# Kernel optimization log

Hardware: AMD Instinct MI355X
Metric: run time of the kernel (lower is better)

## Reference

```python
"""One layer of a bidirectional hybrid encoder (Griffin-style gated parallel branches), run on two request batches with shared weights.

Inputs:  x_prompt (BATCH, SEQ, D_MODEL), x_sample (DEC_BATCH, DEC_SEQ, D_MODEL), per-layer weights stacked on a leading DEPTH axis.
Outputs: (y_prompt (BATCH, SEQ, D_MODEL), y_sample (DEC_BATCH, DEC_SEQ, D_MODEL)).

Per layer: h = RMSNorm(x); one combined projection h @ w_in gives q/k/v for 3 dilated-window attention head groups
(LongNet-style, ALiBi bias, groups combined by softmax denominators), u/v for a chunked gMLP spatial-gating unit,
and two per-channel sigmoid gate logits. Each branch is projected to D_MODEL, gated, summed, then one output
projection and a residual add. Then RMSNorm -> squared-ReLU MLP -> residual add. Final RMSNorm.
"""
import jax, jax.numpy as jnp
from jax import lax
import numpy as np

D_MODEL = 1024
BATCH = 16
SEQ = 4096
DEPTH = 1
DEC_BATCH = 4
DEC_SEQ = 8192

HEAD_DIM = 64
HEADS_PER_GROUP = 8
ATTN_PATTERNS = ((128, 1), (512, 4), (2048, 16))
N_GROUPS = len(ATTN_PATTERNS)
N_ATTN_HEADS = N_GROUPS * HEADS_PER_GROUP
ATTN_WIDTH = N_ATTN_HEADS * HEAD_DIM
ATTN_OUT = HEADS_PER_GROUP * HEAD_DIM
SGU_WIDTH = D_MODEL
CHUNK = 128
SGU_GROUPS = 8
SGU_GROUP_DIM = SGU_WIDTH // SGU_GROUPS
D_FF = 4 * D_MODEL
IN_COLS = 3 * ATTN_WIDTH + 2 * SGU_WIDTH + 2 * D_MODEL
EPS = 1e-6
MASK_VALUE = -1e30


def rms_norm(x, g):
    xf = x.astype(jnp.float32)
    y = xf * lax.rsqrt(jnp.mean(xf * xf, axis=-1, keepdims=True) + EPS)
    return (y * g.astype(jnp.float32)).astype(x.dtype)


def alibi_slopes(n):
    return jnp.asarray(2.0 ** (-8.0 * np.arange(1, n + 1) / n), dtype=jnp.float32)


def dilated_window_attention(q, k, v, window, dilation, slopes):
    """Bidirectional dilated sliding-window attention with ALiBi.
    q, k, v: (B, S, H, hd); slopes: (H,).
    Query t attends to keys t + dilation * j, |j| <= window / (2 * dilation).
    Positions are regrouped by residue mod dilation, so each residue class is a
    plain banded window of radius n over a length-S/dilation subsequence.
    Returns normalised output (B,S,H,hd) f32, row max (B,S,H), softmax denominator (B,S,H)."""
    B, S, H, hd = q.shape
    d = dilation
    n = window // (2 * d)
    L = S // d
    nb = -(-L // n)
    Lp = nb * n

    def by_residue(t):
        return t.reshape(B, L, d, H, hd).transpose(0, 2, 1, 3, 4)

    qr, kr, vr = by_residue(q), by_residue(k), by_residue(v)
    qb = jnp.pad(qr, ((0, 0), (0, 0), (0, Lp - L), (0, 0), (0, 0))).reshape(B, d, nb, n, H, hd)
    kv_pad = ((0, 0), (0, 0), (n, Lp - L + n), (0, 0), (0, 0))

    def band(t):
        tb = jnp.pad(t, kv_pad).reshape(B, d, nb + 2, n, H, hd)
        return jnp.concatenate([tb[:, :, :nb], tb[:, :, 1:nb + 1], tb[:, :, 2:]], axis=3)

    kb, vb = band(kr), band(vr)
    s = jnp.einsum('bciqhe,bcikhe->bcihqk', qb, kb,
                   preferred_element_type=jnp.float32) * (hd ** -0.5)
    rel = jnp.arange(3 * n)[None, :] - n - jnp.arange(n)[:, None]
    m_k = jnp.arange(nb)[:, None] * n + jnp.arange(3 * n)[None, :] - n
    valid = (jnp.abs(rel) <= n)[None] & ((m_k >= 0) & (m_k < L))[:, None, :]
    dist = (d * jnp.abs(rel)).astype(jnp.float32)
    s = s - slopes[:, None, None] * dist[None]
    s = jnp.where(valid[None, None, :, None], s, MASK_VALUE)
    row_max = jnp.max(s, axis=-1)
    p = jnp.exp(s - row_max[..., None])
    denom = jnp.sum(p, axis=-1)
    o = jnp.einsum('bcihqk,bcikhe->bciqhe', p, vb.astype(jnp.float32))
    o = o / jnp.swapaxes(denom, -1, -2)[..., None]

    def from_residue(t):
        t = t.reshape((B, d, Lp) + t.shape[4:])[:, :, :L]
        t = jnp.moveaxis(t, 1, 2)
        return t.reshape((B, S) + t.shape[3:])

    return (from_residue(o),
            from_residue(jnp.swapaxes(row_max, -1, -2)),
            from_residue(jnp.swapaxes(denom, -1, -2)))


def attention_mixer(q, k, v):
    """q,k,v: (B,S,N_GROUPS,HEADS_PER_GROUP,HEAD_DIM). Head j of every group is combined
    with weights proportional to each group's softmax denominator -> (B,S,HEADS_PER_GROUP,HEAD_DIM)."""
    slopes = alibi_slopes(N_ATTN_HEADS).reshape(N_GROUPS, HEADS_PER_GROUP)
    outs, maxs, dens = [], [], []
    for g, (window, dilation) in enumerate(ATTN_PATTERNS):
        o, mx, dn = dilated_window_attention(q[:, :, g], k[:, :, g], v[:, :, g], window, dilation, slopes[g])
        outs.append(o); maxs.append(mx); dens.append(dn)
    outs = jnp.stack(outs)
    maxs = jnp.stack(maxs)
    dens = jnp.stack(dens)
    w = dens * jnp.exp(maxs - jnp.max(maxs, axis=0, keepdims=True))
    return jnp.sum(w[..., None] * outs, axis=0) / jnp.sum(w, axis=0)[..., None]


def spatial_gating(u, v, w_s, b_s, g_sgu):
    """gMLP spatial gating within chunks of CHUNK positions, full (bidirectional) W_s per channel group.
    u, v: (B,S,SGU_WIDTH); w_s: (SGU_GROUPS,CHUNK,CHUNK); b_s: (SGU_GROUPS,CHUNK)."""
    B, S, _ = u.shape
    v = rms_norm(v, g_sgu)
    vc = v.reshape(B, S // CHUNK, CHUNK, SGU_GROUPS, SGU_GROUP_DIM)
    mixed = jnp.einsum('gts,bcsge->bctge', w_s, vc) + b_s.T[None, None, :, :, None]
    return u * mixed.reshape(B, S, SGU_WIDTH)


def encoder_layer(x, g_mix, w_in, w_s, b_s, g_sgu, w_branch_a, w_branch_b, w_out, g_mlp, w_up, w_down):
    B, S, _ = x.shape
    h = rms_norm(x, g_mix)
    proj = h @ w_in
    cuts = np.cumsum([ATTN_WIDTH, ATTN_WIDTH, ATTN_WIDTH, 2 * SGU_WIDTH, D_MODEL]).tolist()
    q, k, v, z, ga, gb = jnp.split(proj, cuts, axis=-1)
    hshape = (B, S, N_GROUPS, HEADS_PER_GROUP, HEAD_DIM)
    attn = attention_mixer(q.reshape(hshape), k.reshape(hshape), v.reshape(hshape))
    attn = attn.reshape(B, S, ATTN_OUT).astype(x.dtype)
    z = jax.nn.gelu(z, approximate=False)
    u, vs = jnp.split(z, 2, axis=-1)
    sgu = spatial_gating(u, vs, w_s, b_s, g_sgu)
    merged = jax.nn.sigmoid(ga) * (attn @ w_branch_a) + jax.nn.sigmoid(gb) * (sgu @ w_branch_b)
    x = x + merged @ w_out
    h2 = rms_norm(x, g_mlp)
    x = x + jnp.square(jax.nn.relu(h2 @ w_up)) @ w_down
    return x


def encoder_forward(x, g_mix, w_in, w_s, b_s, g_sgu, w_branch_a, w_branch_b, w_out, g_mlp, w_up, w_down, g_final):
    for l in range(DEPTH):
        x = encoder_layer(x, g_mix[l], w_in[l], w_s[l], b_s[l], g_sgu[l], w_branch_a[l], w_branch_b[l],
                          w_out[l], g_mlp[l], w_up[l], w_down[l])
    return rms_norm(x, g_final)


def setup_inputs(seed: int = 0) -> dict:
    key = jax.random.key(seed)
    ks = jax.random.split(key, 16)
    f32 = jnp.float32

    def normal(k, shape, scale):
        return jax.random.normal(k, shape, f32) * scale

    return {
        "x_prompt": normal(ks[0], (BATCH, SEQ, D_MODEL), 1.0),
        "x_sample": normal(ks[1], (DEC_BATCH, DEC_SEQ, D_MODEL), 1.0),
        "g_mix": 1.0 + normal(ks[2], (DEPTH, D_MODEL), 0.02),
        "w_in": normal(ks[3], (DEPTH, D_MODEL, IN_COLS), D_MODEL ** -0.5),
        "w_s": normal(ks[4], (DEPTH, SGU_GROUPS, CHUNK, CHUNK), CHUNK ** -0.5),
        "b_s": 1.0 + normal(ks[5], (DEPTH, SGU_GROUPS, CHUNK), 0.02),
        "g_sgu": 1.0 + normal(ks[6], (DEPTH, SGU_WIDTH), 0.02),
        "w_branch_a": normal(ks[7], (DEPTH, ATTN_OUT, D_MODEL), ATTN_OUT ** -0.5),
        "w_branch_b": normal(ks[8], (DEPTH, SGU_WIDTH, D_MODEL), SGU_WIDTH ** -0.5),
        "w_out": normal(ks[9], (DEPTH, D_MODEL, D_MODEL), D_MODEL ** -0.5),
        "g_mlp": 1.0 + normal(ks[10], (DEPTH, D_MODEL), 0.02),
        "w_up": normal(ks[11], (DEPTH, D_MODEL, D_FF), D_MODEL ** -0.5),
        "w_down": normal(ks[12], (DEPTH, D_FF, D_MODEL), D_FF ** -0.5),
        "g_final": 1.0 + normal(ks[13], (D_MODEL,), 0.02),
    }


def reference(x_prompt, x_sample, g_mix, w_in, w_s, b_s, g_sgu, w_branch_a, w_branch_b, w_out,
              g_mlp, w_up, w_down, g_final):
    y_prompt = encoder_forward(x_prompt, g_mix, w_in, w_s, b_s, g_sgu, w_branch_a, w_branch_b, w_out,
                               g_mlp, w_up, w_down, g_final)
    y_sample = encoder_forward(x_sample, g_mix, w_in, w_s, b_s, g_sgu, w_branch_a, w_branch_b, w_out,
                               g_mlp, w_up, w_down, g_final)
    return (y_prompt, y_sample)
```

## Files before the change

kernel.hip:

```cpp
#include <hip/hip_runtime.h>
#include <hip/hip_cooperative_groups.h>
#include <cstdio>
#include <cstdint>
namespace cg = cooperative_groups;

#define LAS __attribute__((address_space(3)))
typedef unsigned short bf16_t;
typedef short bf16x8 __attribute__((ext_vector_type(8)));
typedef short s16x4 __attribute__((ext_vector_type(4)));
typedef float f32x4 __attribute__((ext_vector_type(4)));
typedef float f32x2 __attribute__((ext_vector_type(2)));
typedef unsigned u32x4 __attribute__((ext_vector_type(4)));
typedef unsigned u32x2 __attribute__((ext_vector_type(2)));

constexpr int DM = 1024, MC = 32768, NCHUNK = 3, M_ALL = MC * NCHUNK;
constexpr int IN_COLS = 8704, QKV_W = 4608, UV_W = 2048, GG_W = 2048, FF = 4096, AO = 512;
constexpr float EPS = 1e-6f;
constexpr float LOG2E = 1.4426950408889634f;

constexpr size_t MiB = 1u << 20;
constexpr size_t WS_CTL = 0, CTL_BYTES = 1536 * 1024;
constexpr size_t WS_BAR = 1536 * 1024, BAR_BYTES = 16384;
constexpr int LDS_MISC_OFF = 131072 + 512;
constexpr size_t OFF_RSQV = 0, OFF_RSQ1 = 512 * 1024, OFF_RSQ2 = 1024 * 1024, OFF_PCNT = 1408 * 1024;
constexpr size_t WS_RSX = 2 * MiB;
constexpr size_t WS_WIN = 4 * MiB, WS_WA = 22 * MiB, WS_WB = 24 * MiB, WS_WO = 26 * MiB, WS_WUP = 28 * MiB, WS_WDN = 36 * MiB;
constexpr size_t WS_H = 48 * MiB;
constexpr size_t WS_QKV = 112 * MiB;
constexpr size_t WS_UV = 400 * MiB;
constexpr size_t WS_GG = 528 * MiB;
constexpr size_t WS_PO = 656 * MiB;
constexpr size_t WS_PS = 720 * MiB;
constexpr size_t WS_ATTN = 724 * MiB;
constexpr size_t WS_SGU = 788 * MiB;
constexpr size_t WS_END = 852 * MiB;
constexpr size_t WS_T1 = WS_QKV;
constexpr size_t WS_MERGED = WS_QKV + 128 * MiB;
constexpr size_t WS_X1B = WS_QKV + 192 * MiB;
constexpr size_t WS_UP = WS_UV;

constexpr int LDS_BYTES = 147456;
#ifndef MK_MULTI
#define MK_MULTI 0
#endif
#ifndef EXP_SS
#define EXP_SS true
#endif
#ifndef EXP_GMODE
#define EXP_GMODE 2
#endif
#ifndef EXP_SKIP_MIX
#define EXP_SKIP_MIX 0
#endif

namespace pg8 {
constexpr int BM = 256, BK = 64, HALF = 128, HTB = HALF * BK * 2, STAGE_BYTES = 8 * HTB, NXCD = 8, WGM = 8;
__host__ __device__ __forceinline__ int lds_byte(int r, int c) { const int st = (r >> 4) * 2 + (c >> 5), rr = r & 15, cc = c & 31, ob = rr * 64 + cc * 2; return st * 1024 + (ob ^ (((ob >> 9) & 1) << 5)); }
__host__ __device__ __forceinline__ void stage_rc(int b, int& R, int& C) { const int st = b / 1024, sb = b % 1024, swz = sb ^ (((sb >> 9) & 1) << 5); R = (st >> 1) * 16 + swz / 64; C = (st & 1) * 32 + (swz % 64) / 2; }
// ... 24 lines not shown
    const f32x2 s = (v * v) * (-0.72134752044f);
    f32x2 e; e.x = __builtin_amdgcn_exp2f(s.x); e.y = __builtin_amdgcn_exp2f(s.y);
    const f32x2 m = v * (q * e), r = v - m;
    f32x2 o; o.x = v.x < 0.f ? m.x : r.x; o.y = v.y < 0.f ? m.y : r.y; return o;
}
__device__ __forceinline__ f32x4 gelu4(f32x4 v) { f32x2 a = gelu_pk((f32x2){v[0], v[1]}), b = gelu_pk((f32x2){v[2], v[3]}); return (f32x4){a.x, a.y, b.x, b.y}; }
__device__ __forceinline__ float sigm(float x) { return __builtin_amdgcn_rcpf(1.0f + __builtin_amdgcn_exp2f(-x * LOG2E)); }
__device__ __forceinline__ f32x4 sigm4(f32x4 v) { return (f32x4){sigm(v[0]), sigm(v[1]), sigm(v[2]), sigm(v[3])}; }
__device__ __forceinline__ u32x4 pack8(f32x4 v0, f32x4 v1) { u32x4 w; w.x = cvt_pk_bf16(v0[0], v0[1]); w.y = cvt_pk_bf16(v0[2], v0[3]); w.z = cvt_pk_bf16(v1[0], v1[1]); w.w = cvt_pk_bf16(v1[2], v1[3]); return w; }
__device__ __forceinline__ float bf_lo(unsigned w) { return __uint_as_float(w << 16); }
__device__ __forceinline__ float bf_hi(unsigned w) { return __uint_as_float(w & 0xffff0000u); }
__device__ __forceinline__ float dot4(f32x4 v) { return (v[0] * v[0] + v[1] * v[1]) + (v[2] * v[2] + v[3] * v[3]); }

struct EpiProj {
    static constexpr bool PERM = true, AFTER_DRAIN = false;
    bf16_t* qkv; bf16_t* uv; bf16_t* gg; float* rowsq;
    template <int MODE, bool SS>
    __device__ __forceinline__ void tile(const f32x4 (&acc)[2][2][4][2], bf16_t* base, int ld, int row0, int col0) const {
#pragma unroll
        for (int ai = 0; ai < 2; ++ai)
#pragma unroll
            for (int m = 0; m < 4; ++m) { const int row = row0 + ai * HALF + m * 16; bf16_t* rowp = base + (size_t)row * ld + col0; float ss = 0.f;
#pragma unroll
                for (int bj = 0; bj < 2; ++bj) { f32x4 v0 = acc[ai][bj][m][0], v1 = acc[ai][bj][m][1];
                    if (MODE == 1) { v0 = gelu4(v0); v1 = gelu4(v1); }
                    if (MODE == 2) { v0 = sigm4(v0); v1 = sigm4(v1); }
                    if (SS) ss += dot4(v0) + dot4(v1);
                    *(u32x4*)(rowp + bj * HALF) = pack8(v0, v1); }
                if (SS) { ss += __shfl_xor(ss, 16); ss += __shfl_xor(ss, 32); if ((threadIdx.x & 48) == 0) unsafeAtomicAdd(rowsq + row, ss); }
                asm volatile("" ::: "memory"); }
    }
    __device__ __forceinline__ void operator()(const f32x4 (&acc)[2][2][4][2], const Unit& u, int wr, int wc, int fr, int fq) const {
        const int pn = u.pn, row0 = u.pm * BM + wr * 64 + fr, cw = wc * 32 + 8 * fq;
        if (pn < 18) tile<0, false>(acc, qkv, QKV_W, row0, pn * 256 + cw);
        else if (pn < 22) tile<1, false>(acc, uv, UV_W, row0, (pn - 18) * 256 + cw);
        else if (pn < 26) tile<1, EXP_SS>(acc, uv, UV_W, row0, (pn - 18) * 256 + cw);
        else tile<EXP_GMODE, false>(acc, gg, GG_W, row0, (pn - 26) * 256 + cw);
    }
};
struct EpiM1 {
    static constexpr bool PERM = true, AFTER_DRAIN = false;
    const bf16_t* gate; bf16_t* t1;
    __device__ __forceinline__ void operator()(const f32x4 (&acc)[2][2][4][2], const Unit& u, int wr, int wc, int fr, int fq) const {
        const int row0 = u.pm * BM + wr * 64 + fr, col0 = u.pn * BM + wc * 32 + 8 * fq;
#pragma unroll
        for (int ai = 0; ai < 2; ++ai)
#pragma unroll
            for (int m = 0; m < 4; ++m) { const size_t row = row0 + ai * HALF + m * 16;
#pragma unroll
                for (int bj = 0; bj < 2; ++bj) { const u32x4 gw = *(const u32x4*)(gate + row * GG_W + col0 + bj * HALF);
                    f32x4 v0 = acc[ai][bj][m][0], v1 = acc[ai][bj][m][1];
                    v0 = v0 * (f32x4){bf_lo(gw.x), bf_hi(gw.x), bf_lo(gw.y), bf_hi(gw.y)}; v1 = v1 * (f32x4){bf_lo(gw.z), bf_hi(gw.z), bf_lo(gw.w), bf_hi(gw.w)};
                    *(u32x4*)(t1 + row * DM + col0 + bj * HALF) = pack8(v0, v1); }
                if (m & 1) asm volatile("" ::: "memory"); }
    }
};
struct EpiM2 {
    static constexpr bool PERM = true, AFTER_DRAIN = false;
    const bf16_t* gate; const bf16_t* t1; bf16_t* merged;
    __device__ __forceinline__ void operator()(const f32x4 (&acc)[2][2][4][2], const Unit& u, int wr, int wc, int fr, int fq) const {
        const int row0 = u.pm * BM + wr * 64 + fr, col0 = u.pn * BM + wc * 32 + 8 * fq;
#pragma unroll
        for (int ai = 0; ai < 2; ++ai)
#pragma unroll
            for (int m = 0; m < 4; ++m) { const size_t row = row0 + ai * HALF + m * 16;
#pragma unroll
                for (int bj = 0; bj < 2; ++bj) { const u32x4 gw = *(const u32x4*)(gate + row * GG_W + col0 + bj * HALF);
// ... 11 lines not shown
#pragma unroll
        for (int ai = 0; ai < 2; ++ai)
#pragma unroll
            for (int m = 0; m < 4; ++m) { const size_t row = row0 + ai * HALF + m * 16;
#pragma unroll
                for (int bj = 0; bj < 2; ++bj) { const u32x4 aw = *(const u32x4*)(gg + row * GG_W + col0 + bj * HALF), bw = *(const u32x4*)(gg + row * GG_W + 1024 + col0 + bj * HALF);
                    const f32x4 sa0 = (f32x4){bf_lo(aw.x), bf_hi(aw.x), bf_lo(aw.y), bf_hi(aw.y)}, sa1 = (f32x4){bf_lo(aw.z), bf_hi(aw.z), bf_lo(aw.w), bf_hi(aw.w)};
                    f32x4 sb0 = (f32x4){bf_lo(bw.x), bf_hi(bw.x), bf_lo(bw.y), bf_hi(bw.y)}, sb1 = (f32x4){bf_lo(bw.z), bf_hi(bw.z), bf_lo(bw.w), bf_hi(bw.w)};
                    const f32x4 tiny = (f32x4){1e-30f, 1e-30f, 1e-30f, 1e-30f};
                    sb0 = __builtin_elementwise_max(sb0, tiny); sb1 = __builtin_elementwise_max(sb1, tiny);
                    const f32x4 r0 = sa0 * (f32x4){__builtin_amdgcn_rcpf(sb0[0]), __builtin_amdgcn_rcpf(sb0[1]), __builtin_amdgcn_rcpf(sb0[2]), __builtin_amdgcn_rcpf(sb0[3])};
                    const f32x4 r1 = sa1 * (f32x4){__builtin_amdgcn_rcpf(sb1[0]), __builtin_amdgcn_rcpf(sb1[1]), __builtin_amdgcn_rcpf(sb1[2]), __builtin_amdgcn_rcpf(sb1[3])};
                    acc[ai][bj][m][0] *= r0; acc[ai][bj][m][1] *= r1; }
                if (m & 1) asm volatile("" ::: "memory"); }
    }
};
struct EpiMerge {
    const bf16_t* gg; bf16_t* merged;
    __device__ __forceinline__ void operator()(f32x4 (&acc)[2][2][4][2], const Unit& u, int wr, int wc, int fr, int fq) const {
        const int row0 = u.pm * BM + wr * 64 + fr, col0 = u.pn * BM + wc * 32 + 8 * fq;
#pragma unroll
        for (int ai = 0; ai < 2; ++ai)
#pragma unroll
            for (int m = 0; m < 4; ++m) { const size_t row = row0 + ai * HALF + m * 16;
#pragma unroll
                for (int bj = 0; bj < 2; ++bj) { const u32x4 bw = *(const u32x4*)(gg + row * GG_W + 1024 + col0 + bj * HALF);
                    const f32x4 v0 = acc[ai][bj][m][0] * (f32x4){bf_lo(bw.x), bf_hi(bw.x), bf_lo(bw.y), bf_hi(bw.y)}, v1 = acc[ai][bj][m][1] * (f32x4){bf_lo(bw.z), bf_hi(bw.z), bf_lo(bw.w), bf_hi(bw.w)};
                    *(u32x4*)(merged + row * DM + col0 + bj * HALF) = pack8(v0, v1); }
                if (m & 1) asm volatile("" ::: "memory"); }
    }
};
template <bool WB16> struct EpiRes {
    static constexpr bool PERM = true, AFTER_DRAIN = false;
    const bf16_t* hi; const float* rsx; float* xo; bf16_t* xb; float* rowsq;
    __device__ __forceinline__ void operator()(const f32x4 (&acc)[2][2][4][2], const Unit& u, int wr, int wc, int fr, int fq) const {
        const int row0 = u.pm * BM + wr * 64 + fr, col0 = u.pn * BM + wc * 32 + 8 * fq;
#pragma unroll
        for (int ai = 0; ai < 2; ++ai)
#pragma unroll
            for (int m = 0; m < 4; ++m) { const size_t row = row0 + ai * HALF + m * 16; float ss = 0.f; const float rx = rsx[row];
#pragma unroll
                for (int bj = 0; bj < 2; ++bj) { const size_t off = row * DM + col0 + bj * HALF;
                    const u32x4 hw = *(const u32x4*)(hi + off);
                    const f32x4 a0 = (f32x4){bf_lo(hw.x), bf_hi(hw.x), bf_lo(hw.y), bf_hi(hw.y)} * rx, a1 = (f32x4){bf_lo(hw.z), bf_hi(hw.z), bf_lo(hw.w), bf_hi(hw.w)} * rx;
                    const f32x4 v0 = a0 + acc[ai][bj][m][0], v1 = a1 + acc[ai][bj][m][1];
                    ss += dot4(v0) + dot4(v1);
                    if (!WB16) { *(f32x4*)(xo + off) = v0; *(f32x4*)(xo + off + 4) = v1; }
                    if (WB16) *(u32x4*)(xb + off) = pack8(v0, v1); }
                ss += __shfl_xor(ss, 16); ss += __shfl_xor(ss, 32); if ((threadIdx.x & 48) == 0) unsafeAtomicAdd(rowsq + row, ss);
                if (m & 1) asm volatile("" ::: "memory"); }
    }
};
struct EpiFinal {
    static constexpr bool PERM = true, AFTER_DRAIN = false;
    const bf16_t* xi; float* xo; float* rowsq; unsigned* cnt; const float* gfin;
    __device__ __forceinline__ void operator()(f32x4 (&acc)[2][2][4][2], const Unit& u, int wr, int wc, int fr, int fq) const {
        const int row0 = u.pm * BM + wr * 64 + fr, col0 = u.pn * BM + wc * 32 + 8 * fq;
#pragma unroll
        for (int ai = 0; ai < 2; ++ai)
#pragma unroll
            for (int m = 0; m < 4; ++m) { const size_t row = row0 + ai * HALF + m * 16; float ss = 0.f;
#pragma unroll
                for (int bj = 0; bj < 2; ++bj) { const size_t off = row * DM + col0 + bj * HALF;
                    const u32x4 xw = *(const u32x4*)(xi + off);
                    acc[ai][bj][m][0] += (f32x4){bf_lo(xw.x), bf_hi(xw.x), bf_lo(xw.y), bf_hi(xw.y)}; acc[ai][bj][m][1] += (f32x4){bf_lo(xw.z), bf_hi(xw.z), bf_lo(xw.w), bf_hi(xw.w)};
                    ss += dot4(acc[ai][bj][m][0]) + dot4(acc[ai][bj][m][1]); }
                ss += __shfl_xor(ss, 16); ss += __shfl_xor(ss, 32); if ((threadIdx.x & 48) == 0) unsafeAtomicAdd(rowsq + row, ss);
                if (m & 1) asm volatile("" ::: "memory"); }
        asm volatile("s_waitcnt vmcnt(0)" ::: "memory");
        unsigned* pc = cnt + 64 * u.pm;
        if ((threadIdx.x & 63) == 0) __hip_atomic_fetch_add(pc, 1u, __ATOMIC_RELAXED, __HIP_MEMORY_SCOPE_AGENT);
        { unsigned sp = 0;
          while ((unsigned)__builtin_amdgcn_readfirstlane(__hip_atomic_load(pc, __ATOMIC_RELAXED, __HIP_MEMORY_SCOPE_AGENT)) < 32u) { __builtin_amdgcn_s_sleep(1); if (++sp > (1u << 22)) break; } }
        f32x4 gv[2][2];
#pragma unroll
        for (int bj = 0; bj < 2; ++bj) { gv[bj][0] = *(const f32x4*)(gfin + col0 + bj * HALF); gv[bj][1] = *(const f32x4*)(gfin + col0 + bj * HALF + 4); }
#pragma unroll
// ... 233 lines not shown
#undef PG8_SB
#undef PG8_STAGE
#undef PG8_LDA
#undef PG8_LDB
#undef PG8_MMA
#undef PG8_WAIT_V
#undef PG8_WAIT_L
#undef PG8_BAR
#undef PG8_SCHED
}
}
using pg8::cvt_pk_bf16;

__device__ __forceinline__ float wave_sum(float v) {
#pragma unroll
    for (int o = 1; o < 64; o <<= 1) v += __shfl_xor(v, o);
    return v;
}
__device__ __forceinline__ s16x4 vtr(LAS const unsigned char* p) { return __builtin_bit_cast(s16x4, __builtin_amdgcn_ds_read_tr16_b64_v4i16((LAS s16x4*)p)); }

__device__ __forceinline__ void p0_transpose_item(const float* W, int K, int N, bf16_t* WT, const float* gk, LAS float* scr, int item, int lane, int ldw = 0) {
    if (ldw == 0) ldw = K;
    const int nblk = N / 32, kb = item / nblk, nb = item % nblk, k0 = 64 * kb, n0 = 32 * nb;
#pragma unroll
    for (int i = 0; i < 32; ++i) { const int kk = 2 * i + (lane >> 5); float w = W[(size_t)(k0 + kk) * N + n0 + (lane & 31)]; if (gk) w *= gk[k0 + kk]; scr[kk * 33 + (lane & 31)] = w; }
    asm volatile("s_waitcnt lgkmcnt(0)" ::: "memory");
    const int c = lane & 7;
#pragma unroll
    for (int j = 0; j < 4; ++j) { const int n = (lane >> 3) + 8 * j; const LAS float* s = scr + (8 * c) * 33 + n;
        u32x4 o; o.x = cvt_pk_bf16(s[0 * 33], s[1 * 33]); o.y = cvt_pk_bf16(s[2 * 33], s[3 * 33]); o.z = cvt_pk_bf16(s[4 * 33], s[5 * 33]); o.w = cvt_pk_bf16(s[6 * 33], s[7 * 33]);
        *(u32x4*)(WT + (size_t)(n0 + n) * ldw + k0 + 8 * c) = o; }
    asm volatile("s_waitcnt lgkmcnt(0)" ::: "memory");
}
__device__ __forceinline__ void hprep_rows(const float* x, bf16_t* h, float* rsx, int gw, int ngw, int lane) {
    for (int m = gw; m < MC / 2; m += ngw) {
        const f32x4* xa = (const f32x4*)(x + (size_t)m * DM) + lane; const f32x4* xb = (const f32x4*)(x + (size_t)(m + MC / 2) * DM) + lane;
        f32x4 va[4], vb[4]; float sa = 0.f, sb = 0.f;
#pragma unroll
        for (int j = 0; j < 4; ++j) { va[j] = xa[64 * j]; vb[j] = xb[64 * j]; }
#pragma unroll
        for (int j = 0; j < 4; ++j) { sa += pg8::dot4(va[j]); sb += pg8::dot4(vb[j]); }
        const float ma = wave_sum(sa) * (1.0f / DM) + EPS, mb = wave_sum(sb) * (1.0f / DM) + EPS;
        const float ra = __builtin_amdgcn_rsqf(ma), rb = __builtin_amdgcn_rsqf(mb);
        if (lane == 0) { rsx[m] = ma * ra; rsx[m + MC / 2] = mb * rb; }
        u32x2* oa = (u32x2*)(h + (size_t)m * DM) + lane; u32x2* ob = (u32x2*)(h + (size_t)(m + MC / 2) * DM) + lane;
#pragma unroll
        for (int j = 0; j < 4; ++j) { u32x2 w; w.x = cvt_pk_bf16(va[j][0] * ra, va[j][1] * ra); w.y = cvt_pk_bf16(va[j][2] * ra, va[j][3] * ra); oa[64 * j] = w;
            u32x2 z; z.x = cvt_pk_bf16(vb[j][0] * rb, vb[j][1] * rb); z.y = cvt_pk_bf16(vb[j][2] * rb, vb[j][3] * rb); ob[64 * j] = z; }
    }
}
__device__ __forceinline__ void final_norm_rows(float* xo, const float* rowsq, const float* gfin, int gw, int ngw, int lane) {
    f32x4 gv[4];
#pragma unroll
    for (int j = 0; j < 4; ++j) gv[j] = ((const f32x4*)gfin)[lane + 64 * j];
    for (int m = gw; m < MC / 2; m += ngw) {
        f32x4* xa = (f32x4*)(xo + (size_t)m * DM) + lane; f32x4* xb = (f32x4*)(xo + (size_t)(m + MC / 2) * DM) + lane;
        const float qa = rowsq[m], qb = rowsq[m + MC / 2];
        f32x4 va[4], vb[4];
#pragma unroll
        for (int j = 0; j < 4; ++j) { va[j] = xa[64 * j]; vb[j] = xb[64 * j]; }
        const float ra = __builtin_amdgcn_rsqf(qa * (1.0f / DM) + EPS), rb = __builtin_amdgcn_rsqf(qb * (1.0f / DM) + EPS);
#pragma unroll
        for (int j = 0; j < 4; ++j) { xa[64 * j] = va[j] * ra * gv[j]; xb[64 * j] = vb[j] * rb * gv[j]; }
    }
}

__device__ __forceinline__ void att_dma16(const void* g, LAS void* l) {
    asm volatile("s_mov_b32 m0, %0\n\ts_nop 0\n\tglobal_load_lds_dwordx4 %1, off" :: "s"((unsigned)(size_t)l), "v"(g) : "memory", "m0");
}
struct AUnit { int g, hj, seq, r, m0, dsh, L; };
__device__ __forceinline__ void attn_decode(int uid, bool combine, int S, AUnit& u) {
    int rem; if (combine) { u.g = 0; rem = uid; } else { u.g = 1 + (uid >> 11); rem = uid & 2047; }
    u.hj = rem & 7; const int blk = rem >> 3;
    u.dsh = 2 * u.g;
    const int lgb = (S == 4096) ? 5 : 6;
    u.seq = blk >> lgb; const int bs = blk & ((1 << lgb) - 1);
    u.L = S >> u.dsh; const int lgr = lgb - u.dsh;
    u.r = bs >> lgr; u.m0 = (bs & ((1 << lgr) - 1)) << 7;
}
template <bool COMBINE>
__device__ __forceinline__ void attn_phase(LAS unsigned char* lds, const bf16_t* qkv, int S, bf16_t* po, float* ps, bf16_t* attn, int vcu, int G, int tid, int lane, int wave) {
    const int nunits = COMBINE ? 2048 : 4096;
    const int fr = lane & 15, fq = lane >> 4;
    bf16x8 qn0, qn1;
    int uid = vcu; if (uid >= nunits) return;
    AUnit cur; attn_decode(uid, COMBINE, S, cur);
#define ATT_STAGE(U, B) do { _Pragma("unroll") for (int i = 0; i < 4; ++i) { const int seg = wave * 4 + i, row = seg * 8 + (lane >> 3), cp = lane & 7; const int mm = (U).m0 - 64 + row; \
        const bool ok = (mm >= 0) && (mm < (U).L); const size_t grow = (size_t)(U).seq * S + ((size_t)(ok ? mm : 0) << (U).dsh) + (U).r; \
        const bf16_t* p = qkv + grow * QKV_W + 1536 + (U).g * 512 + (U).hj * 64; \
        const int chk = cp ^ (row & 7), chv = cp ^ ((((row >> 1) & 1) << 1) | (((row >> 2) & 1) << 2)); \
        att_dma16(p + chk * 8, lds + (B) * 65536 + seg * 1024); \
        att_dma16(p + 1536 + chv * 8, lds + (B) * 65536 + 32768 + seg * 1024); } \
        { const int mq_ = (U).m0 + 16 * wave + fr; const size_t rq_ = (size_t)(U).seq * S + ((size_t)mq_ << (U).dsh) + (U).r; \
          const bf16_t* qp_ = qkv + rq_ * QKV_W + (U).g * 512 + (U).hj * 64 + 8 * fq; qn0 = *(const bf16x8*)qp_; qn1 = *(const bf16x8*)(qp_ + 32); } } while (0)
    int buf = 0;
    ATT_STAGE(cur, 0);
    asm volatile("s_waitcnt vmcnt(0)" ::: "memory");
    for (;;) {
        asm volatile("s_waitcnt vmcnt(4)" ::: "memory");
        __syncthreads();
        LAS unsigned char* kimg = lds + buf * 65536; LAS unsigned char* vimg = kimg + 32768;
        const int mq = cur.m0 + 16 * wave + fr;
        const size_t rowq = (size_t)cur.seq * S + ((size_t)mq << cur.dsh) + cur.r;
        const bf16x8 qf0 = qn0, qf1 = qn1;
        f32x2 s1, s2; u32x2 pa[4], pb[4];
        if constexpr (COMBINE) {
            s1 = *(const f32x2*)(ps + (rowq * 8 + cur.hj) * 2); s2 = *(const f32x2*)(ps + (((size_t)MC + rowq) * 8 + cur.hj) * 2);
            const bf16_t* p1 = po + rowq * AO + cur.hj * 64 + 4 * fq; const bf16_t* p2 = p1 + (size_t)MC * AO;
#pragma unroll
            for (int dt = 0; dt < 4; ++dt) { pa[dt] = *(const u32x2*)(p1 + 16 * dt); pb[dt] = *(const u32x2*)(p2 + 16 * dt); }
        }
        const int nuid = uid + G; const bool hn = nuid < nunits;
        if (hn) { AUnit nxt; attn_decode(nuid, COMBINE, S, nxt); ATT_STAGE(nxt, buf ^ 1); }
        __builtin_amdgcn_sched_barrier(0);
        f32x4 st[9];
        { const int sw = fr & 7; const LAS unsigned char* kb = kimg + (16 * wave + fr) * 128; const int o0 = (fq ^ sw) << 4, o1 = ((4 + fq) ^ sw) << 4;
#pragma unroll
          for (int j = 0; j < 9; ++j) { const bf16x8 k0 = *(const LAS bf16x8*)(kb + j * 2048 + o0), k1 = *(const LAS bf16x8*)(kb + j * 2048 + o1);
              f32x4 z = (f32x4){0.f, 0.f, 0.f, 0.f};
              z = __builtin_amdgcn_mfma_f32_16x16x32_bf16(k0, qf0, z, 0, 0, 0); st[j] = __builtin_amdgcn_mfma_f32_16x16x32_bf16(k1, qf1, z, 0, 0, 0);
              if (j % 3 == 2) __builtin_amdgcn_sched_barrier(0); } }
        const float slope = __builtin_amdgcn_exp2f(-(float)(cur.g * 8 + cur.hj + 1) * (8.0f / 24.0f));
        const float c2 = slope * (float)(1 << cur.dsh) * LOG2E, sc2 = 0.125f * LOG2E;
        float mx = -3.0e38f;
        if ((cur.m0 == 0) || (cur.m0 + 128 >= cur.L)) {
#pragma unroll
            for (int j = 0; j < 9; ++j)
#pragma unroll
                for (int e = 0; e < 4; ++e) { const int rel = 16 * j - 64 + 4 * fq + e - fr; const int ar = rel < 0 ? -rel : rel; const int mk = mq + rel;
                    const bool ok = (ar <= 64) && (mk >= 0) && (mk < cur.L);
                    const float s = ok ? (st[j][e] * sc2 - c2 * (float)ar) : -1.0e30f; st[j][e] = s; mx = fmaxf(mx, s); }
        } else {
            const int d0 = 4 * fq - fr; const float c2d = c2 * (float)d0;
#pragma unroll
            for (int j = 0; j < 9; ++j)
#pragma unroll
                for (int e = 0; e < 4; ++e) { const float t = c2 * (float)(16 * j - 64 + e) + c2d;
                    float s;
                    if (j <= 3) s = st[j][e] * sc2 + t; else if (j >= 5) s = st[j][e] * sc2 - t; else s = st[j][e] * sc2 - __builtin_fabsf(t);
                    if (j == 0) s = (d0 + e < 0) ? -1.0e30f : s;
                    if (j == 8) s = (d0 + e > 0) ? -1.0e30f : s;
                    st[j][e] = s; mx = fmaxf(mx, s); }
        }
        mx = fmaxf(mx, __shfl_xor(mx, 16)); mx = fmaxf(mx, __shfl_xor(mx, 32));
        float lsum = 0.f;
#pragma unroll
        for (int j = 0; j < 9; ++j)
#pragma unroll
            for (int e = 0; e < 4; ++e) { const float p = __builtin_amdgcn_exp2f(st[j][e] - mx); st[j][e] = p; lsum += p; }
        lsum += __shfl_xor(lsum, 16); lsum += __shfl_xor(lsum, 32);
        __builtin_amdgcn_sched_barrier(0);
        f32x4 o[4];
#pragma unroll
        for (int dt = 0; dt < 4; ++dt) o[dt] = (f32x4){0.f, 0.f, 0.f, 0.f};
        { const int q = fr >> 2, p = fr & 3; const int fs = ((q >> 1) & 1) | ((fq & 1) << 1);
          const LAS unsigned char* vb = vimg + (16 * wave + 4 * fq + q) * 128 + p * 8;
          int vo[4];
#pragma unroll
          for (int dt = 0; dt < 4; ++dt) vo[dt] = (dt ^ fs) << 5;
#pragma unroll
          for (int kk = 0; kk < 5; ++kk) {
              u32x4 pw; pw.x = cvt_pk_bf16(st[2 * kk][0], st[2 * kk][1]); pw.y = cvt_pk_bf16(st[2 * kk][2], st[2 * kk][3]);
              if (kk < 4) { pw.z = cvt_pk_bf16(st[2 * kk + 1 < 9 ? 2 * kk + 1 : 8][0], st[2 * kk + 1 < 9 ? 2 * kk + 1 : 8][1]); pw.w = cvt_pk_bf16(st[2 * kk + 1 < 9 ? 2 * kk + 1 : 8][2], st[2 * kk + 1 < 9 ? 2 * kk + 1 : 8][3]); }
              else { pw.z = 0u; pw.w = 0u; }
              const bf16x8 pf = __builtin_bit_cast(bf16x8, pw);
              const int T0 = 2 * kk, T1 = (2 * kk + 1 < 9) ? 2 * kk + 1 : 8;
#pragma unroll
              for (int dt = 0; dt < 4; ++dt) { const s16x4 a = vtr(vb + T0 * 2048 + vo[dt]), b = vtr(vb + T1 * 2048 + vo[dt]);
                  const bf16x8 vf = __builtin_shufflevector(a, b, 0, 1, 2, 3, 4, 5, 6, 7);
                  o[dt] = __builtin_amdgcn_mfma_f32_16x16x32_bf16(vf, pf, o[dt], 0, 0, 0); }
              __builtin_amdgcn_sched_barrier(0); } }
        if constexpr (!COMBINE) {
            const float inv = 1.0f / lsum; const size_t prow = (size_t)(cur.g - 1) * MC + rowq;
            bf16_t* op = po + prow * AO + cur.hj * 64 + 4 * fq;
#pragma unroll
            for (int dt = 0; dt < 4; ++dt) { u32x2 w; w.x = cvt_pk_bf16(o[dt][0] * inv, o[dt][1] * inv); w.y = cvt_pk_bf16(o[dt][2] * inv, o[dt][3] * inv); *(u32x2*)(op + 16 * dt) = w; }
            if (fq == 0) *(f32x2*)(ps + (prow * 8 + cur.hj) * 2) = (f32x2){mx, lsum};
        } else {
            const float Mx = fmaxf(mx, fmaxf(s1.x, s2.x));
            const float e0 = __builtin_amdgcn_exp2f(mx - Mx), w1 = s1.y * __builtin_amdgcn_exp2f(s1.x - Mx), w2 = s2.y * __builtin_amdgcn_exp2f(s2.x - Mx);
            const float invW = 1.0f / (lsum * e0 + w1 + w2);
            bf16_t* op = attn + rowq * DM + cur.hj * 64 + 4 * fq;
#pragma unroll
            for (int dt = 0; dt < 4; ++dt) { const u32x2 a = pa[dt], b = pb[dt];
                const float r0 = (o[dt][0] * e0 + w1 * pg8::bf_lo(a.x) + w2 * pg8::bf_lo(b.x)) * invW, r1 = (o[dt][1] * e0 + w1 * pg8::bf_hi(a.x) + w2 * pg8::bf_hi(b.x)) * invW;
                const float r2 = (o[dt][2] * e0 + w1 * pg8::bf_lo(a.y) + w2 * pg8::bf_lo(b.y)) * invW, r3 = (o[dt][3] * e0 + w1 * pg8::bf_hi(a.y) + w2 * pg8::bf_hi(b.y)) * invW;
                u32x2 w; w.x = cvt_pk_bf16(r0, r1); w.y = cvt_pk_bf16(r2, r3); *(u32x2*)(op + 16 * dt) = w; }
        }
        if (!hn) break;
        uid = nuid; attn_decode(uid, COMBINE, S, cur); buf ^= 1;
    }
#undef ATT_STAGE
    asm volatile("s_waitcnt vmcnt(0)" ::: "memory");
    __syncthreads();
}

// ... 106 lines not shown
            __builtin_amdgcn_fence(__ATOMIC_ACQUIRE, "agent");
            asm volatile("s_waitcnt vmcnt(0)" ::: "memory");
        }
    }
    __syncthreads();
}

struct Args { const float* in[14]; float* out; unsigned char* ws; int ph_lo, ph_hi; };
constexpr int N_PHASES = 22;

__global__ void __launch_bounds__(512, 2) mega_fwd(Args a) {
    extern __shared__ __attribute__((aligned(16))) unsigned char lds_raw[];
    LAS unsigned char* lds = (LAS unsigned char*)lds_raw;
    cg::grid_group grid = cg::this_grid();
    const int G = gridDim.x, bx = blockIdx.x;
    const int vcu = (G % 8 == 0) ? (bx % 8) * (G / 8) + bx / 8 : bx;
    volatile LAS unsigned* misc = (volatile LAS unsigned*)(lds + LDS_MISC_OFF);
    if (threadIdx.x < 2) misc[threadIdx.x] = 0u;
    __syncthreads();
    const XcdBarrier xbar = xcd_barrier_post((unsigned*)(a.ws + WS_BAR), misc);
    grid.sync();
#define WSP(T, off) ((T*)(ws + (off)))
    for (int ph = a.ph_lo; ph < a.ph_hi; ++ph) {
        if (ph != a.ph_lo) xcd_barrier(xbar);
        size_t zoff = 0; asm volatile("" : "+s"(zoff)); unsigned char* ws = a.ws + zoff;
        int tid = threadIdx.x; asm volatile("" : "+v"(tid));
        const int lane = tid & 63, wave = __builtin_amdgcn_readfirstlane(tid >> 6);
        const int gw = vcu * 8 + wave, ngw = G * 8;
        if (ph == 0) {
            LAS float* scr = (LAS float*)(lds + wave * 16384);
            constexpr int I_IN = (DM / 64) * (IN_COLS / 32), I_A = (AO / 64) * (DM / 32), I_B = (DM / 64) * (DM / 32), I_O = I_B, I_UP = (DM / 64) * (FF / 32), I_DN = (FF / 64) * (DM / 32);
            constexpr int NITEMS = I_IN + I_A + I_B + I_O + I_UP + I_DN;
            for (int it = gw; it < I_IN; it += ngw) p0_transpose_item(a.in[3], DM, IN_COLS, WSP(bf16_t, WS_WIN), a.in[2], scr, it, lane);
            hprep_rows(a.in[0], WSP(bf16_t, WS_H), WSP(float, WS_RSX), gw, ngw, lane);
            for (int i = gw * 64 + lane; i < (int)(CTL_BYTES / 16); i += ngw * 64) WSP(f32x4, WS_CTL)[i] = (f32x4){0.f, 0.f, 0.f, 0.f};
            continue;
        }
        const int c = (ph - 1) / 7, k = (ph - 1) % 7;
        const float* xin = (c < 2) ? a.in[0] + (size_t)c * MC * DM : a.in[1];
        float* xout = a.out + (size_t)c * MC * DM;
        const int S = (c < 2) ? 4096 : 8192;
        float* rsqv = WSP(float, OFF_RSQV) + c * MC; float* rsq1 = WSP(float, OFF_RSQ1) + c * MC; float* rsq2 = WSP(float, OFF_RSQ2) + c * MC;
        if (k == 0) {
            pg8::Gemm g{WSP(bf16_t, WS_H), WSP(bf16_t, WS_WIN), MC, IN_COLS, DM}; pg8::StaticOrder So; So.init(MC, IN_COLS, G, bx);
            pg8::EpiProj E{WSP(bf16_t, WS_QKV), WSP(bf16_t, WS_UV), WSP(bf16_t, WS_GG), rsqv};
            pg8::gemm_phase<pg8::EpiProj, pg8::StaticOrder, true, true>(lds, g, So, E);
        } else if (k == 1) {
            if (c == 0) {
                LAS float* scr = (LAS float*)(lds + wave * 16384);
                constexpr int I_A = (AO / 64) * (DM / 32), I_B = (DM / 64) * (DM / 32), I_O = I_B, I_UP = (DM / 64) * (FF / 32), I_DN = (FF / 64) * (DM / 32);
                for (int it = gw; it < I_A + I_B + I_O + I_UP + I_DN; it += ngw) {
                    int r = it;
                    if (r < I_A) { p0_transpose_item(a.in[7], AO, DM, WSP(bf16_t, WS_WA), nullptr, scr, r, lane, DM); continue; } r -= I_A;
                    if (r < I_B) { p0_transpose_item(a.in[8], DM, DM, WSP(bf16_t, WS_WB), nullptr, scr, r, lane); continue; } r -= I_B;
                    if (r < I_O) { p0_transpose_item(a.in[9], DM, DM, WSP(bf16_t, WS_WO), nullptr, scr, r, lane); continue; } r -= I_O;
                    if (r < I_UP) { p0_transpose_item(a.in[11], DM, FF, WSP(bf16_t, WS_WUP), a.in[10], scr, r, lane); continue; } r -= I_UP;
                    p0_transpose_item(a.in[12], FF, DM, WSP(bf16_t, WS_WDN), nullptr, scr, r, lane);
                }
                __syncthreads();
            }
            if (!(EXP_SKIP_MIX & 1)) attn_phase<false>(lds, WSP(bf16_t, WS_QKV), S, WSP(bf16_t, WS_PO), WSP(float, WS_PS), WSP(bf16_t, WS_ATTN), vcu, G, tid, lane, wave);
        } else if (k == 2) {
            if (EXP_SKIP_MIX & 1) { for (size_t i = (size_t)gw * 64 + lane; i < (size_t)MC * AO / 8; i += (size_t)ngw * 64) WSP(u32x4, WS_ATTN)[i] = (EXP_SKIP_MIX & 4) ? *(const u32x4*)(WSP(bf16_t, WS_QKV) + (i >> 6) * QKV_W + (i & 63) * 8) : (u32x4){0u, 0u, 0u, 0u}; }
            else attn_phase<true>(lds, WSP(bf16_t, WS_QKV), S, WSP(bf16_t, WS_PO), WSP(float, WS_PS), WSP(bf16_t, WS_ATTN), vcu, G, tid, lane, wave);
            if (EXP_SKIP_MIX & 2) { for (size_t i = (size_t)gw * 64 + lane; i < (size_t)MC * DM / 8; i += (size_t)ngw * 64) WSP(u32x4, WS_SGU)[i] = (EXP_SKIP_MIX & 4) ? *(const u32x4*)(WSP(bf16_t, WS_UV) + (i >> 7) * UV_W + (i & 127) * 8) : (u32x4){0u, 0u, 0u, 0u}; }
            else sgu_phase(lds, WSP(bf16_t, WS_UV), rsqv, a.in[4], a.in[5], a.in[6], WSP(bf16_t, WS_SGU), vcu, G, tid, lane, wave);
        } else if (k == 3 && (EXP_SKIP_MIX & 8)) {
            for (size_t i = (size_t)gw * 64 + lane; i < (size_t)MC * DM / 8; i += (size_t)ngw * 64) WSP(u32x4, WS_MERGED)[i] = *(const u32x4*)(WSP(bf16_t, WS_GG) + (i >> 7) * GG_W + ((i >> 7) & 1) * 1024 + (i & 127) * 8);
        } else if (k == 3) {
            pg8::StaticOrder So; So.init(MC, DM, G, bx);
            pg8::EpiMid Mh{WSP(bf16_t, WS_GG)}; pg8::EpiMerge E{WSP(bf16_t, WS_GG), WSP(bf16_t, WS_MERGED)};
            pg8::gemm_phase_dual<pg8::EpiMid, pg8::EpiMerge, pg8::StaticOrder>(lds, WSP(bf16_t, WS_ATTN), WSP(bf16_t, WS_WA), AO / 64, WSP(bf16_t, WS_SGU), WSP(bf16_t, WS_WB), DM / 64, DM, So, Mh, E);
        } else if (k == 4) {
            pg8::Gemm g{WSP(bf16_t, WS_MERGED), WSP(bf16_t, WS_WO), MC, DM, DM}; pg8::StaticOrder So; So.init(MC, DM, G, bx);
            pg8::EpiRes<true> E{WSP(bf16_t, WS_H), WSP(float, WS_RSX) + (size_t)c * MC, xout, WSP(bf16_t, WS_X1B), rsq1};
            pg8::gemm_phase<pg8::EpiRes<true>, pg8::StaticOrder, true, true>(lds, g, So, E);
        } else if (k == 5) {
            if (c + 1 < NCHUNK) { const float* xn = (c + 1 < 2) ? a.in[0] + (size_t)(c + 1) * MC * DM : a.in[1]; hprep_rows(xn, WSP(bf16_t, WS_H), WSP(float, WS_RSX) + (size_t)(c + 1) * MC, gw, ngw, lane); }
            pg8::Gemm g{WSP(bf16_t, WS_X1B), WSP(bf16_t, WS_WUP), MC, FF, DM}; pg8::StaticOrder So; So.init(MC, FF, G, bx);
            pg8::EpiUp E{rsq1, WSP(bf16_t, WS_UP)};
            pg8::gemm_phase<pg8::EpiUp, pg8::StaticOrder, true, true>(lds, g, So, E);
        } else {
            pg8::Gemm g{WSP(bf16_t, WS_UP), WSP(bf16_t, WS_WDN), MC, DM, FF}; pg8::StaticOrder So; So.init(MC, DM, G, bx);
            pg8::EpiFinal E{WSP(bf16_t, WS_X1B), xout, rsq2, WSP(unsigned, OFF_PCNT) + (size_t)c * 128 * 64, a.in[13]};
            pg8::gemm_phase<pg8::EpiFinal, pg8::StaticOrder, true, true>(lds, g, So, E);
        }
    }
}

extern "C" void kernel_launch(void* const* d_in, const int* in_sizes, int n_in, void* d_out, int out_size, void* d_ws, size_t ws_size, hipStream_t stream) {
    static int grid = 0;
    if (grid == 0) {
        if (n_in != 14 || out_size != M_ALL * DM || ws_size < WS_END) { fprintf(stderr, "kernel_launch: unexpected shapes (n_in %d out %d ws %zu); nothing launched\n", n_in, out_size, ws_size); grid = -1; return; }
        int dev = 0, cus = 0, per_cu = 0;
        if (hipGetDevice(&dev) != hipSuccess || hipDeviceGetAttribute(&cus, hipDeviceAttributeMultiprocessorCount, dev) != hipSuccess) { grid = -1; return; }
        if (hipFuncSetAttribute((const void*)mega_fwd, hipFuncAttributeMaxDynamicSharedMemorySize, LDS_BYTES) != hipSuccess) { fprintf(stderr, "kernel_launch: hipFuncSetAttribute failed\n"); grid = -1; return; }
        if (hipOccupancyMaxActiveBlocksPerMultiprocessor(&per_cu, (const void*)mega_fwd, 512, LDS_BYTES) != hipSuccess || per_cu < 1) { fprintf(stderr, "kernel_launch: occupancy query gave %d\n", per_cu); per_cu = 1; }
        (void)hipGetLastError();
        grid = cus * per_cu;
    }
    if (grid < 0) return;
    (void)hipMemsetAsync((char*)d_ws + WS_BAR, 0, BAR_BYTES, stream);
    Args a{};
    for (int i = 0; i < 14; ++i) a.in[i] = (const float*)d_in[i];
    a.out = (float*)d_out; a.ws = (unsigned char*)d_ws;
#if MK_MULTI
    for (int p = 0; p < N_PHASES; ++p) { a.ph_lo = p; a.ph_hi = p + 1; hipLaunchKernelGGL(mega_fwd, dim3(grid), dim3(512), LDS_BYTES, stream, a); }
#else
    a.ph_lo = 0; a.ph_hi = N_PHASES;
    void* args[] = {&a};
    hipError_t e = hipLaunchCooperativeKernel((const void*)mega_fwd, dim3(grid), dim3(512), args, LDS_BYTES, stream);
// ... 4 lines not shown
```

Baseline: 4.806 ms.

## Store QKV head-major, read fp32 residual directly, restructure attention masking

New measurement: 4.789 ms. About the same (-0.4%).

```diff
diff --git a/kernel.hip b/kernel.hip
--- a/kernel.hip
+++ b/kernel.hip
@@ -23,7 +23,6 @@
 constexpr size_t WS_BAR = 1536 * 1024, BAR_BYTES = 16384;
 constexpr int LDS_MISC_OFF = 131072 + 512;
 constexpr size_t OFF_RSQV = 0, OFF_RSQ1 = 512 * 1024, OFF_RSQ2 = 1024 * 1024, OFF_PCNT = 1408 * 1024;
-constexpr size_t WS_RSX = 2 * MiB;
 constexpr size_t WS_WIN = 4 * MiB, WS_WA = 22 * MiB, WS_WB = 24 * MiB, WS_WO = 26 * MiB, WS_WUP = 28 * MiB, WS_WDN = 36 * MiB;
 constexpr size_t WS_H = 48 * MiB;
 constexpr size_t WS_QKV = 112 * MiB;
@@ -114,7 +113,16 @@
     }
     __device__ __forceinline__ void operator()(const f32x4 (&acc)[2][2][4][2], const Unit& u, int wr, int wc, int fr, int fq) const {
         const int pn = u.pn, row0 = u.pm * BM + wr * 64 + fr, cw = wc * 32 + 8 * fq;
-        if (pn < 18) tile<0, false>(acc, qkv, QKV_W, row0, pn * 256 + cw);
+        if (pn < 18) {
+#pragma unroll
+            for (int ai = 0; ai < 2; ++ai)
+#pragma unroll
+                for (int m = 0; m < 4; ++m) { const int row = row0 + ai * HALF + m * 16;
+#pragma unroll
+                    for (int bj = 0; bj < 2; ++bj) { const int hh = pn * 4 + bj * 2 + (wc >> 1);
+                        *(u32x4*)(qkv + ((size_t)hh * MC + row) * 64 + (wc & 1) * 32 + 8 * fq) = pack8(acc[ai][bj][m][0], acc[ai][bj][m][1]); }
+                    asm volatile("" ::: "memory"); }
+        }
         else if (pn < 22) tile<1, false>(acc, uv, UV_W, row0, (pn - 18) * 256 + cw);
         else if (pn < 26) tile<1, EXP_SS>(acc, uv, UV_W, row0, (pn - 18) * 256 + cw);
         else tile<EXP_GMODE, false>(acc, gg, GG_W, row0, (pn - 26) * 256 + cw);
@@ -192,17 +200,16 @@
 };
 template <bool WB16> struct EpiRes {
     static constexpr bool PERM = true, AFTER_DRAIN = false;
-    const bf16_t* hi; const float* rsx; float* xo; bf16_t* xb; float* rowsq;
+    const float* xi; float* xo; bf16_t* xb; float* rowsq;
     __device__ __forceinline__ void operator()(const f32x4 (&acc)[2][2][4][2], const Unit& u, int wr, int wc, int fr, int fq) const {
         const int row0 = u.pm * BM + wr * 64 + fr, col0 = u.pn * BM + wc * 32 + 8 * fq;
 #pragma unroll
         for (int ai = 0; ai < 2; ++ai)
 #pragma unroll
-            for (int m = 0; m < 4; ++m) { const size_t row = row0 + ai * HALF + m * 16; float ss = 0.f; const float rx = rsx[row];
+            for (int m = 0; m < 4; ++m) { const size_t row = row0 + ai * HALF + m * 16; float ss = 0.f;
 #pragma unroll
                 for (int bj = 0; bj < 2; ++bj) { const size_t off = row * DM + col0 + bj * HALF;
-                    const u32x4 hw = *(const u32x4*)(hi + off);
-                    const f32x4 a0 = (f32x4){bf_lo(hw.x), bf_hi(hw.x), bf_lo(hw.y), bf_hi(hw.y)} * rx, a1 = (f32x4){bf_lo(hw.z), bf_hi(hw.z), bf_lo(hw.w), bf_hi(hw.w)} * rx;
+                    const f32x4 a0 = *(const f32x4*)(xi + off), a1 = *(const f32x4*)(xi + off + 4);
                     const f32x4 v0 = a0 + acc[ai][bj][m][0], v1 = a1 + acc[ai][bj][m][1];
                     ss += dot4(v0) + dot4(v1);
                     if (!WB16) { *(f32x4*)(xo + off) = v0; *(f32x4*)(xo + off + 4) = v1; }
@@ -502,7 +509,7 @@
         *(u32x4*)(WT + (size_t)(n0 + n) * ldw + k0 + 8 * c) = o; }
     asm volatile("s_waitcnt lgkmcnt(0)" ::: "memory");
 }
-__device__ __forceinline__ void hprep_rows(const float* x, bf16_t* h, float* rsx, int gw, int ngw, int lane) {
+__device__ __forceinline__ void hprep_rows(const float* x, bf16_t* h, int gw, int ngw, int lane) {
     for (int m = gw; m < MC / 2; m += ngw) {
         const f32x4* xa = (const f32x4*)(x + (size_t)m * DM) + lane; const f32x4* xb = (const f32x4*)(x + (size_t)(m + MC / 2) * DM) + lane;
         f32x4 va[4], vb[4]; float sa = 0.f, sb = 0.f;
@@ -510,9 +517,7 @@
         for (int j = 0; j < 4; ++j) { va[j] = xa[64 * j]; vb[j] = xb[64 * j]; }
 #pragma unroll
         for (int j = 0; j < 4; ++j) { sa += pg8::dot4(va[j]); sb += pg8::dot4(vb[j]); }
-        const float ma = wave_sum(sa) * (1.0f / DM) + EPS, mb = wave_sum(sb) * (1.0f / DM) + EPS;
-        const float ra = __builtin_amdgcn_rsqf(ma), rb = __builtin_amdgcn_rsqf(mb);
-        if (lane == 0) { rsx[m] = ma * ra; rsx[m + MC / 2] = mb * rb; }
+        const float ra = __builtin_amdgcn_rsqf(wave_sum(sa) * (1.0f / DM) + EPS), rb = __builtin_amdgcn_rsqf(wave_sum(sb) * (1.0f / DM) + EPS);
         u32x2* oa = (u32x2*)(h + (size_t)m * DM) + lane; u32x2* ob = (u32x2*)(h + (size_t)(m + MC / 2) * DM) + lane;
 #pragma unroll
         for (int j = 0; j < 4; ++j) { u32x2 w; w.x = cvt_pk_bf16(va[j][0] * ra, va[j][1] * ra); w.y = cvt_pk_bf16(va[j][2] * ra, va[j][3] * ra); oa[64 * j] = w;
@@ -557,12 +562,12 @@
     AUnit cur; attn_decode(uid, COMBINE, S, cur);
 #define ATT_STAGE(U, B) do { _Pragma("unroll") for (int i = 0; i < 4; ++i) { const int seg = wave * 4 + i, row = seg * 8 + (lane >> 3), cp = lane & 7; const int mm = (U).m0 - 64 + row; \
         const bool ok = (mm >= 0) && (mm < (U).L); const size_t grow = (size_t)(U).seq * S + ((size_t)(ok ? mm : 0) << (U).dsh) + (U).r; \
-        const bf16_t* p = qkv + grow * QKV_W + 1536 + (U).g * 512 + (U).hj * 64; \
+        const bf16_t* p = qkv + ((size_t)(24 + (U).g * 8 + (U).hj) * MC + grow) * 64; \
         const int chk = cp ^ (row & 7), chv = cp ^ ((((row >> 1) & 1) << 1) | (((row >> 2) & 1) << 2)); \
         att_dma16(p + chk * 8, lds + (B) * 65536 + seg * 1024); \
-        att_dma16(p + 1536 + chv * 8, lds + (B) * 65536 + 32768 + seg * 1024); } \
+        att_dma16(p + (size_t)24 * MC * 64 + chv * 8, lds + (B) * 65536 + 32768 + seg * 1024); } \
         { const int mq_ = (U).m0 + 16 * wave + fr; const size_t rq_ = (size_t)(U).seq * S + ((size_t)mq_ << (U).dsh) + (U).r; \
-          const bf16_t* qp_ = qkv + rq_ * QKV_W + (U).g * 512 + (U).hj * 64 + 8 * fq; qn0 = *(const bf16x8*)qp_; qn1 = *(const bf16x8*)(qp_ + 32); } } while (0)
+          const bf16_t* qp_ = qkv + ((size_t)((U).g * 8 + (U).hj) * MC + rq_) * 64 + 8 * fq; qn0 = *(const bf16x8*)qp_; qn1 = *(const bf16x8*)(qp_ + 32); } } while (0)
     int buf = 0;
     ATT_STAGE(cur, 0);
     asm volatile("s_waitcnt vmcnt(0)" ::: "memory");
@@ -592,32 +597,29 @@
               if (j % 3 == 2) __builtin_amdgcn_sched_barrier(0); } }
         const float slope = __builtin_amdgcn_exp2f(-(float)(cur.g * 8 + cur.hj + 1) * (8.0f / 24.0f));
         const float c2 = slope * (float)(1 << cur.dsh) * LOG2E, sc2 = 0.125f * LOG2E;
-        float mx = -3.0e38f;
-        if ((cur.m0 == 0) || (cur.m0 + 128 >= cur.L)) {
-#pragma unroll
-            for (int j = 0; j < 9; ++j)
-#pragma unroll
-                for (int e = 0; e < 4; ++e) { const int rel = 16 * j - 64 + 4 * fq + e - fr; const int ar = rel < 0 ? -rel : rel; const int mk = mq + rel;
-                    const bool ok = (ar <= 64) && (mk >= 0) && (mk < cur.L);
-                    const float s = ok ? (st[j][e] * sc2 - c2 * (float)ar) : -1.0e30f; st[j][e] = s; mx = fmaxf(mx, s); }
-        } else {
-            const int d0 = 4 * fq - fr; const float c2d = c2 * (float)d0;
-#pragma unroll
-            for (int j = 0; j < 9; ++j)
-#pragma unroll
-                for (int e = 0; e < 4; ++e) { const float t = c2 * (float)(16 * j - 64 + e) + c2d;
-                    float s;
-                    if (j <= 3) s = st[j][e] * sc2 + t; else if (j >= 5) s = st[j][e] * sc2 - t; else s = st[j][e] * sc2 - __builtin_fabsf(t);
-                    if (j == 0) s = (d0 + e < 0) ? -1.0e30f : s;
-                    if (j == 8) s = (d0 + e > 0) ? -1.0e30f : s;
-                    st[j][e] = s; mx = fmaxf(mx, s); }
-        }
+        float mx = -3.0e38f; float pv[9][4];
+        { const int d0 = 4 * fq - fr; const float c2d = c2 * (float)d0; const int klo = cur.m0 + 16 * wave - 64;
+#pragma unroll
+          for (int j = 0; j < 9; ++j) {
+#pragma unroll
+              for (int e = 0; e < 4; ++e) { const float t = c2 * (float)(16 * j - 64 + e) + c2d;
+                  float s;
+                  if (j <= 3) s = st[j][e] * sc2 + t; else if (j >= 5) s = st[j][e] * sc2 - t; else s = st[j][e] * sc2 - __builtin_fabsf(t);
+                  if (j == 0) s = (d0 + e < 0) ? -1.0e30f : s;
+                  if (j == 8) s = (d0 + e > 0) ? -1.0e30f : s;
+                  pv[j][e] = s; }
+              const int lo = klo + 16 * j;
+              if (lo < 0 || lo + 16 > cur.L) {
+#pragma unroll
+                  for (int e = 0; e < 4; ++e) { const int mk = lo + 4 * fq + e; pv[j][e] = ((unsigned)mk < (unsigned)cur.L) ? pv[j][e] : -1.0e30f; } }
+#pragma unroll
+              for (int e = 0; e < 4; ++e) mx = fmaxf(mx, pv[j][e]); } }
         mx = fmaxf(mx, __shfl_xor(mx, 16)); mx = fmaxf(mx, __shfl_xor(mx, 32));
         float lsum = 0.f;
 #pragma unroll
         for (int j = 0; j < 9; ++j)
 #pragma unroll
-            for (int e = 0; e < 4; ++e) { const float p = __builtin_amdgcn_exp2f(st[j][e] - mx); st[j][e] = p; lsum += p; }
+            for (int e = 0; e < 4; ++e) { const float p = __builtin_amdgcn_exp2f(pv[j][e] - mx); pv[j][e] = p; lsum += p; }
         lsum += __shfl_xor(lsum, 16); lsum += __shfl_xor(lsum, 32);
         __builtin_amdgcn_sched_barrier(0);
         f32x4 o[4];
@@ -630,8 +632,8 @@
           for (int dt = 0; dt < 4; ++dt) vo[dt] = (dt ^ fs) << 5;
 #pragma unroll
           for (int kk = 0; kk < 5; ++kk) {
-              u32x4 pw; pw.x = cvt_pk_bf16(st[2 * kk][0], st[2 * kk][1]); pw.y = cvt_pk_bf16(st[2 * kk][2], st[2 * kk][3]);
-              if (kk < 4) { pw.z = cvt_pk_bf16(st[2 * kk + 1 < 9 ? 2 * kk + 1 : 8][0], st[2 * kk + 1 < 9 ? 2 * kk + 1 : 8][1]); pw.w = cvt_pk_bf16(st[2 * kk + 1 < 9 ? 2 * kk + 1 : 8][2], st[2 * kk + 1 < 9 ? 2 * kk + 1 : 8][3]); }
+              u32x4 pw; pw.x = cvt_pk_bf16(pv[2 * kk][0], pv[2 * kk][1]); pw.y = cvt_pk_bf16(pv[2 * kk][2], pv[2 * kk][3]);
+              if (kk < 4) { pw.z = cvt_pk_bf16(pv[2 * kk + 1 < 9 ? 2 * kk + 1 : 8][0], pv[2 * kk + 1 < 9 ? 2 * kk + 1 : 8][1]); pw.w = cvt_pk_bf16(pv[2 * kk + 1 < 9 ? 2 * kk + 1 : 8][2], pv[2 * kk + 1 < 9 ? 2 * kk + 1 : 8][3]); }
               else { pw.z = 0u; pw.w = 0u; }
               const bf16x8 pf = __builtin_bit_cast(bf16x8, pw);
               const int T0 = 2 * kk, T1 = (2 * kk + 1 < 9) ? 2 * kk + 1 : 8;
@@ -804,7 +806,7 @@
             constexpr int I_IN = (DM / 64) * (IN_COLS / 32), I_A = (AO / 64) * (DM / 32), I_B = (DM / 64) * (DM / 32), I_O = I_B, I_UP = (DM / 64) * (FF / 32), I_DN = (FF / 64) * (DM / 32);
             constexpr int NITEMS = I_IN + I_A + I_B + I_O + I_UP + I_DN;
             for (int it = gw; it < I_IN; it += ngw) p0_transpose_item(a.in[3], DM, IN_COLS, WSP(bf16_t, WS_WIN), a.in[2], scr, it, lane);
-            hprep_rows(a.in[0], WSP(bf16_t, WS_H), WSP(float, WS_RSX), gw, ngw, lane);
+            hprep_rows(a.in[0], WSP(bf16_t, WS_H), gw, ngw, lane);
             for (int i = gw * 64 + lane; i < (int)(CTL_BYTES / 16); i += ngw * 64) WSP(f32x4, WS_CTL)[i] = (f32x4){0.f, 0.f, 0.f, 0.f};
             continue;
         }
@@ -832,6 +834,7 @@
                 __syncthreads();
             }
             if (!(EXP_SKIP_MIX & 1)) attn_phase<false>(lds, WSP(bf16_t, WS_QKV), S, WSP(bf16_t, WS_PO), WSP(float, WS_PS), WSP(bf16_t, WS_ATTN), vcu, G, tid, lane, wave);
+            if (c + 1 < NCHUNK) { const float* xn = (c + 1 < 2) ? a.in[0] + (size_t)(c + 1) * MC * DM : a.in[1]; hprep_rows(xn, WSP(bf16_t, WS_H), gw, ngw, lane); }
         } else if (k == 2) {
             if (EXP_SKIP_MIX & 1) { for (size_t i = (size_t)gw * 64 + lane; i < (size_t)MC * AO / 8; i += (size_t)ngw * 64) WSP(u32x4, WS_ATTN)[i] = (EXP_SKIP_MIX & 4) ? *(const u32x4*)(WSP(bf16_t, WS_QKV) + (i >> 6) * QKV_W + (i & 63) * 8) : (u32x4){0u, 0u, 0u, 0u}; }
             else attn_phase<true>(lds, WSP(bf16_t, WS_QKV), S, WSP(bf16_t, WS_PO), WSP(float, WS_PS), WSP(bf16_t, WS_ATTN), vcu, G, tid, lane, wave);
@@ -845,10 +848,9 @@
             pg8::gemm_phase_dual<pg8::EpiMid, pg8::EpiMerge, pg8::StaticOrder>(lds, WSP(bf16_t, WS_ATTN), WSP(bf16_t, WS_WA), AO / 64, WSP(bf16_t, WS_SGU), WSP(bf16_t, WS_WB), DM / 64, DM, So, Mh, E);
         } else if (k == 4) {
             pg8::Gemm g{WSP(bf16_t, WS_MERGED), WSP(bf16_t, WS_WO), MC, DM, DM}; pg8::StaticOrder So; So.init(MC, DM, G, bx);
-            pg8::EpiRes<true> E{WSP(bf16_t, WS_H), WSP(float, WS_RSX) + (size_t)c * MC, xout, WSP(bf16_t, WS_X1B), rsq1};
+            pg8::EpiRes<true> E{xin, xout, WSP(bf16_t, WS_X1B), rsq1};
             pg8::gemm_phase<pg8::EpiRes<true>, pg8::StaticOrder, true, true>(lds, g, So, E);
         } else if (k == 5) {
-            if (c + 1 < NCHUNK) { const float* xn = (c + 1 < 2) ? a.in[0] + (size_t)(c + 1) * MC * DM : a.in[1]; hprep_rows(xn, WSP(bf16_t, WS_H), WSP(float, WS_RSX) + (size_t)(c + 1) * MC, gw, ngw, lane); }
             pg8::Gemm g{WSP(bf16_t, WS_X1B), WSP(bf16_t, WS_WUP), MC, FF, DM}; pg8::StaticOrder So; So.init(MC, FF, G, bx);
             pg8::EpiUp E{rsq1, WSP(bf16_t, WS_UP)};
             pg8::gemm_phase<pg8::EpiUp, pg8::StaticOrder, true, true>(lds, g, So, E);
```
